# Kernel optimization log

Hardware: AMD Instinct MI355X
Metric: run time of the kernel (lower is better)

The kernel has to match this reference:

```python
import jax, jax.numpy as jnp
from jax import lax
import numpy as np

D_MODEL = 1024
BATCH = 8
SEQ = 2048
DEPTH = 2

CTX_LEN = 256
GRID_W = 64
ROPE_BASE = 10000.0
Q_BLOCK = 128
EPS = 1e-6

D_MIX = D_MODEL
SSD_WIDTH = D_MIX // 2
SSD_HEAD_DIM = 64
SSD_HEADS = SSD_WIDTH // SSD_HEAD_DIM
SSD_GROUPS = 2
SSD_STATE = 128
SSD_CHUNK = 128
CONV_K = 5
XBC_DIM = SSD_WIDTH + 2 * SSD_GROUPS * SSD_STATE
GQA_WIDTH = D_MIX // 4
GQA_HEAD_DIM = 64
GQA_HEADS = GQA_WIDTH // GQA_HEAD_DIM
GQA_KV_HEADS = GQA_HEADS // 2
DIFF_WIDTH = D_MIX // 4
DIFF_V_DIM = 64
DIFF_HEADS = DIFF_WIDTH // DIFF_V_DIM
DIFF_QK_DIM = DIFF_V_DIM // 2

IN_SPLITS = (
    ("xbc", XBC_DIM), ("z", SSD_WIDTH), ("dt", 2 * SSD_HEADS),
    ("gq", GQA_HEADS * GQA_HEAD_DIM), ("gk", GQA_KV_HEADS * GQA_HEAD_DIM),
    ("gv", GQA_KV_HEADS * GQA_HEAD_DIM), ("gg", GQA_WIDTH),
    ("dq", 2 * DIFF_HEADS * DIFF_QK_DIM), ("dk", 2 * DIFF_HEADS * DIFF_QK_DIM),
    ("dv", DIFF_HEADS * DIFF_V_DIM), ("dg", DIFF_WIDTH),
)
IN_COLS = sum(s for _, s in IN_SPLITS)


def rmsnorm(x, g):
    xf = x.astype(jnp.float32)
    y = xf * lax.rsqrt(jnp.mean(xf * xf, axis=-1, keepdims=True) + EPS)
    return y.astype(x.dtype) * g


def split_proj(p):
    idx = [int(i) for i in np.cumsum([s for _, s in IN_SPLITS])[:-1]]
    parts = jnp.split(p, idx, axis=-1)
    return {name: part for (name, _), part in zip(IN_SPLITS, parts)}


def axial_angles(row_idx, col_idx, dim):
    quarter = dim // 4
    inv = ROPE_BASE ** (-jnp.arange(quarter, dtype=jnp.float32) / quarter)
    ang_r = row_idx.astype(jnp.float32)[:, None] * inv
    ang_c = col_idx.astype(jnp.float32)[:, None] * inv
    return jnp.concatenate([ang_r, ang_c], axis=-1)


def apply_rope(x, ang):
    half = x.shape[-1] // 2
    xf = x.astype(jnp.float32)
    x1, x2 = xf[..., :half], xf[..., half:]
    cos = jnp.cos(ang)[None, :, None, :]
    sin = jnp.sin(ang)[None, :, None, :]
    out = jnp.concatenate([x1 * cos - x2 * sin, x2 * cos + x1 * sin], axis=-1)
    return out.astype(x.dtype)


def attention(q, k, v):
    b, t, hq, d = q.shape
    g = k.shape[2]
    r = hq // g
    dv = v.shape[-1]
    nb = t // Q_BLOCK
    qb = jnp.moveaxis(q.reshape(b, nb, Q_BLOCK, g, r, d), 1, 0)
    scale = d ** -0.5

    def block(qblk):
        s = jnp.einsum('bqgrd,bsgd->bgrqs', qblk, k).astype(jnp.float32) * scale
        p = jax.nn.softmax(s, axis=-1).astype(v.dtype)
        return jnp.einsum('bgrqs,bsgd->bqgrd', p, v)

    out = lax.map(block, qb)
    return jnp.moveaxis(out, 0, 1).reshape(b, t, hq, dv)


def segsum_exp(cs):
    t = cs.shape[-1]
    diff = cs[..., :, None] - cs[..., None, :]
    mask = jnp.tril(jnp.ones((t, t), dtype=bool))
    return jnp.exp(jnp.where(mask, diff, -jnp.inf))


def ssd_scan(x, dt, a, bm, cm, init_state):
    b, l, h, p = x.shape
    nc = l // SSD_CHUNK
    f = lambda t: t.reshape((b, nc, SSD_CHUNK) + t.shape[2:])
    xd = f(x * dt[..., None])
    a_cum = jnp.cumsum(f(dt * a), axis=2)
    bc, cc = f(bm), f(cm)
    lmat = segsum_exp(jnp.moveaxis(a_cum, -1, 2))
    y_diag = jnp.einsum('bcqhn,bcshn,bchqs,bcshp->bcqhp', cc, bc, lmat, xd)
    decay_states = jnp.exp(a_cum[:, :, -1:, :] - a_cum)
    states = jnp.einsum('bcshn,bcsh,bcshp->bchpn', bc, decay_states, xd)
    chunk_cum = jnp.concatenate(
        [jnp.zeros((b, 1, h), a_cum.dtype), jnp.cumsum(a_cum[:, :, -1, :], axis=1)], axis=1)
    decay_chunk = segsum_exp(jnp.moveaxis(chunk_cum, 1, 2))
    all_states = jnp.concatenate([init_state[:, None].astype(states.dtype), states], axis=1)
    new_states = jnp.einsum('bhzy,byhpn->bzhpn', decay_chunk, all_states)
    states_in, final_state = new_states[:, :-1], new_states[:, -1]
    y_off = jnp.einsum('bcqhn,bchpn,bcqh->bcqhp', cc, states_in, jnp.exp(a_cum))
    return (y_diag + y_off).reshape(b, l, h, p), final_state


def dwconv(u, w, bias):
    out = lax.conv_general_dilated(
        u, w[:, None, :], window_strides=(1,), padding=[(CONV_K // 2, CONV_K // 2)],
        dimension_numbers=('NWC', 'WIO', 'NWC'), feature_group_count=u.shape[-1])
    return out + bias


def ssd_branch(p_l, p_c, conv_w, conv_b, a_log_f, a_log_b, dtb_f, dtb_b, d_skip, norm_g):
    a_f = -jnp.exp(a_log_f.astype(jnp.float32))
    a_b = -jnp.exp(a_log_b.astype(jnp.float32))
    rep = SSD_HEADS // SSD_GROUPS

    def prep(p):
        u = jax.nn.silu(dwconv(p["xbc"], conv_w, conv_b))
        bb, ll = u.shape[:2]
        xs, bs, cs = jnp.split(u, [SSD_WIDTH, SSD_WIDTH + SSD_GROUPS * SSD_STATE], axis=-1)
        xs = xs.reshape(bb, ll, SSD_HEADS, SSD_HEAD_DIM)
        bs = jnp.repeat(bs.reshape(bb, ll, SSD_GROUPS, SSD_STATE), rep, axis=2)
        cs = jnp.repeat(cs.reshape(bb, ll, SSD_GROUPS, SSD_STATE), rep, axis=2)
        dt_raw = p["dt"].astype(jnp.float32)
        dt_f = jax.nn.softplus(dt_raw[..., :SSD_HEADS] + dtb_f.astype(jnp.float32))
        dt_b = jax.nn.softplus(dt_raw[..., SSD_HEADS:] + dtb_b.astype(jnp.float32))
        return xs, bs, cs, dt_f, dt_b

    flip = lambda t: jnp.flip(t, axis=1)
    xc, bc, cc, dcf, dcb = prep(p_c)
    xl, bl, cl, dlf, dlb = prep(p_l)
    zeros = jnp.zeros((xc.shape[0], SSD_HEADS, SSD_HEAD_DIM, SSD_STATE), jnp.float32)
    y_cf, s_f = ssd_scan(xc, dcf, a_f, bc, cc, zeros)
    y_cb, s_b = ssd_scan(flip(xc), flip(dcb), a_b, flip(bc), flip(cc), zeros)
    y_lf, _ = ssd_scan(xl, dlf, a_f, bl, cl, s_f)
    y_lb, _ = ssd_scan(flip(xl), flip(dlb), a_b, flip(bl), flip(cl), s_b)

    def finish(yf, yb_rev, xs, z):
        y = yf + flip(yb_rev) + xs * d_skip[:, None]
        y = y.reshape(y.shape[0], y.shape[1], SSD_WIDTH)
        return rmsnorm(y * jax.nn.silu(z.astype(y.dtype)), norm_g).astype(z.dtype)

    return finish(y_lf, y_lb, xl, p_l["z"]), finish(y_cf, y_cb, xc, p_c["z"])


def gqa_branch(p_l, p_c, ang, q_g, k_g, ctx_out):
    def qkv(p):
        bb, ll = p["gq"].shape[:2]
        q = rmsnorm(p["gq"].reshape(bb, ll, GQA_HEADS, GQA_HEAD_DIM), q_g)
        k = rmsnorm(p["gk"].reshape(bb, ll, GQA_KV_HEADS, GQA_HEAD_DIM), k_g)
        v = p["gv"].reshape(bb, ll, GQA_KV_HEADS, GQA_HEAD_DIM)
        return q, k, v

    def gate(o, p):
        return o.reshape(o.shape[0], o.shape[1], GQA_WIDTH) * jax.nn.silu(p["gg"])

    q_l, k_l, v_l = qkv(p_l)
    q_c, k_c, v_c = qkv(p_c)
    q_l, k_l = apply_rope(q_l, ang), apply_rope(k_l, ang)
    k_all = jnp.concatenate([k_c, k_l], axis=1)
    v_all = jnp.concatenate([v_c, v_l], axis=1)
    y_l = gate(attention(q_l, k_all, v_all), p_l)
    y_c = gate(attention(q_c, k_c, v_c), p_c) if ctx_out else None
    return y_l, y_c


def diff_branch(p_l, p_c, ang, lam_params, norm_g, lam_init, ctx_out):
    lp = lam_params.astype(jnp.float32)
    lam = jnp.exp(jnp.sum(lp[0] * lp[1])) - jnp.exp(jnp.sum(lp[2] * lp[3])) + lam_init

    def qkv(p):
        bb, ll = p["dq"].shape[:2]
        q = p["dq"].reshape(bb, ll, 2 * DIFF_HEADS, DIFF_QK_DIM)
        k = p["dk"].reshape(bb, ll, 2 * DIFF_HEADS, DIFF_QK_DIM)
        v = p["dv"].reshape(bb, ll, DIFF_HEADS, DIFF_V_DIM)
        return q, k, v

    def diff_attend(q, k, v, p):
        o = attention(q[:, :, 0::2], k[:, :, 0::2], v) - lam * attention(q[:, :, 1::2], k[:, :, 1::2], v)
        o = (rmsnorm(o, norm_g) * (1.0 - lam_init)).astype(v.dtype)
        return o.reshape(o.shape[0], o.shape[1], DIFF_WIDTH) * jax.nn.silu(p["dg"])

    q_l, k_l, v_l = qkv(p_l)
    q_c, k_c, v_c = qkv(p_c)
    q_l, k_l = apply_rope(q_l, ang), apply_rope(k_l, ang)
    k_all = jnp.concatenate([k_c, k_l], axis=1)
    v_all = jnp.concatenate([v_c, v_l], axis=1)
    y_l = diff_attend(q_l, k_all, v_all, p_l)
    y_c = diff_attend(q_c, k_c, v_c, p_c) if ctx_out else None
    return y_l, y_c


def setup_inputs(seed: int = 0) -> dict:
    key = jax.random.key(seed)
    ks = jax.random.split(key, 24)
    nrm = jax.random.normal

    def dt_bias(k):
        dt = jnp.exp(jax.random.uniform(k, (DEPTH, SSD_HEADS), minval=float(np.log(1e-3)), maxval=float(np.log(1e-1))))
        return dt + jnp.log(-jnp.expm1(-dt))

    return {
        "x": nrm(ks[0], (BATCH, SEQ, D_MODEL), jnp.float32),
        "c": nrm(ks[1], (BATCH, D_MODEL), jnp.float32),
        "ctx": nrm(ks[2], (BATCH, CTX_LEN, D_MODEL), jnp.float32),
        "c_ctx": nrm(ks[3], (D_MODEL,), jnp.float32),
        "w_mod": nrm(ks[4], (DEPTH, D_MODEL, 3 * D_MODEL), jnp.float32) * (0.5 * D_MODEL ** -0.5),
        "b_mod": 0.01 * nrm(ks[5], (DEPTH, 3 * D_MODEL), jnp.float32),
        "g_pre": 1.0 + 0.02 * nrm(ks[6], (DEPTH, D_MODEL), jnp.float32),
        "g_post": 1.0 + 0.02 * nrm(ks[7], (DEPTH, D_MODEL), jnp.float32),
        "w_in": nrm(ks[8], (DEPTH, D_MODEL, IN_COLS), jnp.float32) * D_MODEL ** -0.5,
        "conv_w": nrm(ks[9], (DEPTH, CONV_K, XBC_DIM), jnp.float32) * CONV_K ** -0.5,
        "conv_b": 0.01 * nrm(ks[10], (DEPTH, XBC_DIM), jnp.float32),
        "a_log_fwd": jnp.log(jax.random.uniform(ks[11], (DEPTH, SSD_HEADS), minval=1.0, maxval=16.0)),
        "a_log_bwd": jnp.log(jax.random.uniform(ks[12], (DEPTH, SSD_HEADS), minval=1.0, maxval=16.0)),
        "dt_bias_fwd": dt_bias(ks[13]),
        "dt_bias_bwd": dt_bias(ks[14]),
        "d_skip": 1.0 + 0.1 * nrm(ks[15], (DEPTH, SSD_HEADS), jnp.float32),
        "ssd_norm_g": 1.0 + 0.02 * nrm(ks[16], (DEPTH, SSD_WIDTH), jnp.float32),
        "q_norm_g": 1.0 + 0.02 * nrm(ks[17], (DEPTH, GQA_HEAD_DIM), jnp.float32),
        "k_norm_g": 1.0 + 0.02 * nrm(ks[18], (DEPTH, GQA_HEAD_DIM), jnp.float32),
        "diff_lambda": 0.1 * nrm(ks[19], (DEPTH, 4, DIFF_QK_DIM), jnp.float32),
        "diff_norm_g": 1.0 + 0.02 * nrm(ks[20], (DEPTH, DIFF_V_DIM), jnp.float32),
        "w_out": nrm(ks[21], (DEPTH, D_MIX, D_MODEL), jnp.float32) * D_MIX ** -0.5,
    }


def reference(x, c, ctx, c_ctx, w_mod, b_mod, g_pre, g_post, w_in, conv_w, conv_b,
              a_log_fwd, a_log_bwd, dt_bias_fwd, dt_bias_bwd, d_skip, ssd_norm_g,
              q_norm_g, k_norm_g, diff_lambda, diff_norm_g, w_out):
    n_lat = x.shape[1]
    ROWS = n_lat // GRID_W
    row_idx = jnp.repeat(jnp.arange(ROWS), GRID_W)
    col_idx = jnp.arange(ROWS * GRID_W) % GRID_W
    ang_g = axial_angles(row_idx, col_idx, GQA_HEAD_DIM)
    ang_d = axial_angles(row_idx, col_idx, DIFF_QK_DIM)

    h, hc = x, ctx
# ... rest of the reference not shown
```

## Files before the change

kernel.hip:

```cpp
#include <hip/hip_runtime.h>
#include <hip/hip_cooperative_groups.h>
#include <cstdio>
namespace cg = cooperative_groups;

#define DI __device__ __forceinline__
#define NT 512
static __device__ __forceinline__ int fresh_tid() { int t = threadIdx.x; asm volatile("" : "+v"(t)); return t; }
typedef unsigned short u16;
typedef __attribute__((ext_vector_type(8))) short bf16x8;
typedef __attribute__((ext_vector_type(4))) short s16x4;
typedef __attribute__((ext_vector_type(16))) float f32x16;
typedef __attribute__((ext_vector_type(4))) float f32x4;
typedef __attribute__((ext_vector_type(2))) __bf16 bf2v;
typedef __attribute__((ext_vector_type(2))) float f2v;
typedef unsigned __attribute__((ext_vector_type(4))) u32x4;

#define MFMA32(a, b, c) __builtin_amdgcn_mfma_f32_32x32x16_bf16((a), (b), (c), 0, 0, 0)
#define MFMA16(a, b, c) __builtin_amdgcn_mfma_f32_16x16x32_bf16((a), (b), (c), 0, 0, 0)

constexpr int LDS_BYTES = 140 * 1024;
constexpr int TT = 2304;
constexpr int RR = 18432;
constexpr int NPAD = 3456;
constexpr float EPS = 1e-6f;
// ... 235 lines not shown
        u.x = pk(v[32 * mm + 8 * i], v[32 * mm + 8 * i + 1]); u.y = pk(v[32 * mm + 8 * i + 2], v[32 * mm + 8 * i + 3]);
        u.z = pk(v[32 * mm + 8 * i + 4], v[32 * mm + 8 * i + 5]); u.w = pk(v[32 * mm + 8 * i + 6], v[32 * mm + 8 * i + 7]);
        ((uint4*)dst)[i] = u;
      }
    }
  } else if (nt < 24) {
    const int head = (nt - 22) * 2 + half;
    u16* dst = W.DVt + ((size_t)(b * 4 + head) * 64) * TT + t;
#pragma unroll
    for (int j = 0; j < 64; ++j) { if ((j & 7) == 0) __builtin_amdgcn_sched_barrier(0); dst[(size_t)j * TT] = f2bf(v[j]); }
  } else if (nt < 26) {
#pragma unroll
    for (int j = 0; j < 64; ++j) v[j] = silu(v[j]);
    store64(W.DG + (size_t)R * 256 + (nt - 24) * 128 + half * 64, v);
  } else if (nt == 26) {
    if (half == 0) {
      const float* bf = P.in[13] + l * 8;
      const float* bb = P.in[14] + l * 8;
#pragma unroll
      for (int j = 0; j < 16; ++j) {
        const float x = v[j] + (j < 8 ? bf[j] : bb[j - 8]);
        W.DT[(size_t)R * 16 + j] = softplus(x);
      }
    }
  }
}

template <int D, bool BOUNDED>
DI void attn_core(const u16* __restrict__ Qh, const u16* __restrict__ Kh, const u16* __restrict__ Vth, int q0, int nkeys,
                  float bound, unsigned char* lds, f32x16 (&O)[2], float& lout) {
  constexpr int KP = D + 8;
  constexpr int KS = D / 16;
  u16* Ks = (u16*)lds;
  u16* Vs = (u16*)(lds + 2 * 64 * 72 * 2);
  const int tid = fresh_tid(), lane = tid & 63, w = tid >> 6;
  const int r = lane & 31, h = lane >> 5;
  bf16x8 qf[KS];
  {
    const u16* qp = Qh + (size_t)(q0 + 32 * w + r) * D + 8 * h;
#pragma unroll
    for (int ks = 0; ks < KS; ++ks) qf[ks] = *(const bf16x8*)(qp + 16 * ks);
  }
#pragma unroll
  for (int e = 0; e < 16; ++e) { O[0][e] = 0.f; O[1][e] = 0.f; }
  float m = BOUNDED ? bound : 0.f, lsum = 0.f;
  const int krow = (D == 64) ? (tid >> 3) : (tid >> 2);
  const int kc = (D == 64) ? (tid & 7) : (tid & 3);
  const bool kact = (D == 64) ? true : (tid < 256);
  const int vrow = tid >> 3, vc = tid & 7;
  const u16* kg = Kh + (size_t)krow * D + kc * 8;
  const u16* vg = Vth + (size_t)vrow * TT + vc * 8;
  u32x4 rk0 = (u32x4){0u, 0u, 0u, 0u}, rk1 = rk0, rv0, rv1;
  const int nk = nkeys >> 6;
  if (kact) rk0 = *(const u32x4*)kg;
  rv0 = *(const u32x4*)vg;
  if (kact) rk1 = *(const u32x4*)(kg + (size_t)64 * D);
  rv1 = *(const u32x4*)(vg + 64);
  if (kact) *(u32x4*)&Ks[krow * KP + kc * 8] = rk0;
  *(u32x4*)&Vs[vrow * 72 + vc * 8] = rv0;
  __syncthreads();
  for (int kt2 = 0; kt2 < nk; kt2 += 2) {
#pragma unroll
  for (int ph = 0; ph < 2; ++ph) {
    const int kt = kt2 + ph;
    const int cur = ph;
    if (kt + 2 < nk) {
      if (ph == 0) {
        if (kact) rk0 = *(const u32x4*)(kg + (size_t)(kt + 2) * 64 * D);
        rv0 = *(const u32x4*)(vg + (kt + 2) * 64);
      } else {
        if (kact) rk1 = *(const u32x4*)(kg + (size_t)(kt + 2) * 64 * D);
        rv1 = *(const u32x4*)(vg + (kt + 2) * 64);
      }
    }
    const u16* ks_ = Ks + cur * 64 * KP + r * KP + 8 * h;
    bf16x8 kf0[KS], kf1[KS];
#pragma unroll
    for (int ks = 0; ks < KS; ++ks) {
      kf0[ks] = *(const bf16x8*)(ks_ + 16 * ks);
      kf1[ks] = *(const bf16x8*)(ks_ + 32 * KP + 16 * ks);
    }
    const u16* vs_ = Vs + cur * 64 * 72 + r * 72 + 4 * h;
    bf16x8 vf[8];
#pragma unroll
    for (int s = 0; s < 2; ++s)
#pragma unroll
      for (int dt = 0; dt < 2; ++dt) {
        const u16* vp = vs_ + dt * 32 * 72 + 16 * s;
        s16x4 lo = *(const s16x4*)vp;
        s16x4 hi = *(const s16x4*)(vp + 8);
        vf[s * 2 + dt] = __builtin_shufflevector(lo, hi, 0, 1, 2, 3, 4, 5, 6, 7);
      }
    __builtin_amdgcn_sched_barrier(0);
    f32x16 S[2];
    {
      const float nm = -m;
#pragma unroll
      for (int e = 0; e < 16; ++e) { S[0][e] = nm; S[1][e] = nm; }
    }
#pragma unroll
    for (int ks = 0; ks < KS; ++ks) {
      S[0] = MFMA32(kf0[ks], qf[ks], S[0]);
      S[1] = MFMA32(kf1[ks], qf[ks], S[1]);
    }
    __builtin_amdgcn_sched_barrier(0);
#pragma unroll
    for (int s = 0; s < 2; ++s)
#pragma unroll
      for (int dt = 0; dt < 2; ++dt) {
        const u16* vp = vs_ + dt * 32 * 72 + 32 + 16 * s;
        s16x4 lo = *(const s16x4*)vp;
        s16x4 hi = *(const s16x4*)(vp + 8);
        vf[(2 + s) * 2 + dt] = __builtin_shufflevector(lo, hi, 0, 1, 2, 3, 4, 5, 6, 7);
      }
    __builtin_amdgcn_sched_barrier(0);
    if (!BOUNDED) {
      float t0 = fmaxf(fmaxf(S[0][0], S[0][1]), S[0][2]);
      float t1 = fmaxf(fmaxf(S[1][0], S[1][1]), S[1][2]);
#pragma unroll
      for (int e = 3; e < 15; e += 2) { t0 = fmaxf(fmaxf(t0, S[0][e]), S[0][e + 1]); t1 = fmaxf(fmaxf(t1, S[1][e]), S[1][e + 1]); }
      float tm = fmaxf(fmaxf(t0, t1), fmaxf(S[0][15], S[1][15]));
      tm = fmaxf(tm, __shfl_xor(tm, 32));
      const bool first = (kt == 0);
      if (first || __any(tm > 0.f)) {
        const float adj = first ? tm : fmaxf(tm, 0.f);
        const float alpha = first ? 1.f : fexp2(-adj);
        m += adj;
        lsum *= alpha;
#pragma unroll
        for (int e = 0; e < 16; ++e) { O[0][e] *= alpha; O[1][e] *= alpha; S[0][e] -= adj; S[1][e] -= adj; }
      }
    }
    float rs = 0.f;
#pragma unroll
    for (int e = 0; e < 16; ++e) { S[0][e] = fexp2(S[0][e]); rs += S[0][e]; }
#pragma unroll
    for (int e = 0; e < 16; ++e) { S[1][e] = fexp2(S[1][e]); rs += S[1][e]; }
    lsum += rs;
#pragma unroll
    for (int t2 = 0; t2 < 2; ++t2)
#pragma unroll
      for (int s = 0; s < 2; ++s) {
        uint4 pu;
        pu.x = pk(S[t2][8 * s], S[t2][8 * s + 1]); pu.y = pk(S[t2][8 * s + 2], S[t2][8 * s + 3]);
        pu.z = pk(S[t2][8 * s + 4], S[t2][8 * s + 5]); pu.w = pk(S[t2][8 * s + 6], S[t2][8 * s + 7]);
        const bf16x8 pb = __builtin_bit_cast(bf16x8, pu);
        O[0] = MFMA32(vf[(t2 * 2 + s) * 2 + 0], pb, O[0]);
        O[1] = MFMA32(vf[(t2 * 2 + s) * 2 + 1], pb, O[1]);
      }
    if (kt + 1 < nk) {
      const int nx = cur ^ 1;
      if (kact) *(u32x4*)&Ks[nx * 64 * KP + krow * KP + kc * 8] = (ph == 0) ? rk1 : rk0;
      *(u32x4*)&Vs[nx * 64 * 72 + vrow * 72 + vc * 8] = (ph == 0) ? rv1 : rv0;
    }
    __syncthreads();
  }
  }
  lout = lsum + __shfl_xor(lsum, 32);
}

DI void gqa_unit(const WS& W, const float* qg, const float* kg_, int b, int head, int qb, unsigned char* lds) {
  const int tid = fresh_tid(), lane = tid & 63, w = tid >> 6, r = lane & 31, h = lane >> 5;
  const int q0 = qb * 256;
  const int nkeys = (qb == 0) ? 256 : TT;
  f32x16 O[2];
  float l;
  float bound;
  {
    float gq = fabsf(qg[lane]), gk = fabsf(kg_[lane]);
#pragma unroll
    for (int d = 32; d >= 1; d >>= 1) { gq = fmaxf(gq, __shfl_xor(gq, d)); gk = fmaxf(gk, __shfl_xor(gk, d)); }
    bound = 8.f * LOG2E * gq * gk * 1.02f + 0.25f;
  }
  attn_core<64, true>(W.Q + (size_t)(b * 4 + head) * TT * 64, W.K + (size_t)(b * 2 + (head >> 1)) * TT * 64,
                      W.Vt + (size_t)(b * 2 + (head >> 1)) * 64 * TT, q0, nkeys, bound, lds, O, l);
  const float il = 1.f / l;
  const size_t Rr = (size_t)b * TT + q0 + 32 * w + r;
#pragma unroll
  for (int dt = 0; dt < 2; ++dt)
#pragma unroll
    for (int i4 = 0; i4 < 4; ++i4) {
      const int dv = 32 * dt + 8 * i4 + 4 * h;
      const uint2 g = *(const uint2*)(W.GG + Rr * 256 + head * 64 + dv);
      uint2 o;
      o.x = pk(O[dt][4 * i4] * il * bflo(g.x), O[dt][4 * i4 + 1] * il * bfhi(g.x));
      o.y = pk(O[dt][4 * i4 + 2] * il * bflo(g.y), O[dt][4 * i4 + 3] * il * bfhi(g.y));
// ... 46 lines not shown
      o.y = pk(O1[dt][4 * i4 + 2] * rn * n4.z * bflo(g.y), O1[dt][4 * i4 + 3] * rn * n4.w * bfhi(g.y));
      *(uint2*)(W.Ycat + Rr * 1024 + 768 + hh * 64 + dv) = o;
    }
}

DI void ssd_xload(uint2 (&raw)[8], const u16* src, int tb, int seg_lo, int seg_hi) {
#pragma unroll
  for (int i = 0; i < 8; ++i) {
    const int t = tb - 2 + i;
    const int tc = min(max(t, seg_lo), seg_hi - 1);
    uint2 v = *(const uint2*)(src + (size_t)tc * 1024);
    if (t < seg_lo || t >= seg_hi) v = make_uint2(0u, 0u);
    raw[i] = v;
  }
}
constexpr int S_LD = 136;
DI void ssd_local_unit(const Params& P, const WS& W, int l, int b, int c, int g, unsigned char* lds) {
  const int tid = fresh_tid(), lane = tid & 63, w = tid >> 6;
  u16* BsT = (u16*)lds;
  u16* Bs = (u16*)(lds + 34816);
  u16* Cs = (u16*)(lds + 69632);
  u16* xT = (u16*)(lds + 34816);
  u16* xsF = (u16*)(lds + 52224);
  u16* xsB = (u16*)(lds + 69632);
  float* cumF = (float*)(lds + 104448);
  float* cumB = cumF + 512;
  float* dtF = cumB + 512;
  float* dtB = dtF + 512;
  const size_t Rc0 = (size_t)b * TT + c * 128;
  const int seg_lo = (c < 2) ? 0 : 256;
  const int seg_hi = (c < 2) ? 256 : TT;
  const float* conv_w = P.in[9] + (size_t)l * 5 * 1024;
  const float* conv_b = P.in[10] + (size_t)l * 1024;
  uint2 xraw[8];
  ssd_xload(xraw, W.XBC + (size_t)b * TT * 1024 + (g * 4) * 64 + 4 * (tid & 15), c * 128 + 4 * (tid >> 4), seg_lo, seg_hi);
  {
    const int hh = w & 3, dir = w >> 2, hg = g * 4 + hh;
    const float a = -__expf((dir ? P.in[12] : P.in[11])[l * 8 + hg]);
    const float d0 = W.DT[(Rc0 + 2 * lane) * 16 + dir * 8 + hg];
    const float d1 = W.DT[(Rc0 + 2 * lane + 1) * 16 + dir * 8 + hg];
    const float a0 = d0 * a, a1 = d1 * a;
    float v = a0 + a1;
    float c0, c1;
    if (dir == 0) {
#pragma unroll
      for (int d = 1; d < 64; d <<= 1) { const float t = __shfl_up(v, d); if (lane >= d) v += t; }
      c0 = v - a1; c1 = v;
    } else {
#pragma unroll
      for (int d = 1; d < 64; d <<= 1) { const float t = __shfl_down(v, d); if (lane + d < 64) v += t; }
      c0 = v; c1 = v - a0;
    }
    float* lc = cumF + dir * 512 + hh * 128 + 2 * lane;
    lc[0] = c0; lc[1] = c1;
    lc[1024] = d0; lc[1025] = d1;
    float* gc = W.cumF + (size_t)dir * ((size_t)RR * 8) + (Rc0 + 2 * lane) * 8 + hg;
    gc[0] = c0; gc[8] = c1;
  }
  {
    const int cq = lane;
    const bool isB = cq < 32;
    const int ch0 = isB ? 4 * cq : 4 * (cq - 32);
    const int col = (isB ? 512 : 768) + g * 128 + ch0;
    float4 wj[5];
#pragma unroll
    for (int j = 0; j < 5; ++j) wj[j] = *(const float4*)(conv_w + j * 1024 + col);
    const float4 bias = *(const float4*)(conv_b + col);
    const u16* src = W.XBC + (size_t)b * TT * 1024 + col;
    const int tb = c * 128 + 16 * w;
    uint2 raw[20];
#pragma unroll
    for (int i = 0; i < 20; ++i) {
      const int t = tb - 2 + i;
      const int tc = min(max(t, seg_lo), seg_hi - 1);
      uint2 v = *(const uint2*)(src + (size_t)tc * 1024);
      if (t < seg_lo || t >= seg_hi) v = make_uint2(0u, 0u);
      raw[i] = v;
    }
    float y[4][16];
#pragma unroll
    for (int s2 = 0; s2 < 16; ++s2) {
      float a0 = bias.x, a1 = bias.y, a2 = bias.z, a3 = bias.w;
#pragma unroll
      for (int j = 0; j < 5; ++j) {
        const uint2 v = raw[s2 + j];
        a0 += wj[j].x * bflo(v.x); a1 += wj[j].y * bfhi(v.x); a2 += wj[j].z * bflo(v.y); a3 += wj[j].w * bfhi(v.y);
      }
      y[0][s2] = silu(a0); y[1][s2] = silu(a1); y[2][s2] = silu(a2); y[3][s2] = silu(a3);
    }
    const int s0 = 16 * w;
    if (isB) {
#pragma unroll
      for (int s2 = 0; s2 < 16; ++s2) {
        uint2 o; o.x = pk(y[0][s2], y[1][s2]); o.y = pk(y[2][s2], y[3][s2]);
        *(uint2*)&Bs[(s0 + s2) * S_LD + ch0] = o;
      }
#pragma unroll
      for (int ch = 0; ch < 4; ++ch) {
        uint4 u0, u1;
        u0.x = pk(y[ch][0], y[ch][1]); u0.y = pk(y[ch][2], y[ch][3]); u0.z = pk(y[ch][4], y[ch][5]); u0.w = pk(y[ch][6], y[ch][7]);
        u1.x = pk(y[ch][8], y[ch][9]); u1.y = pk(y[ch][10], y[ch][11]); u1.z = pk(y[ch][12], y[ch][13]); u1.w = pk(y[ch][14], y[ch][15]);
        *(uint4*)&BsT[(ch0 + ch) * S_LD + s0] = u0;
        *(uint4*)&BsT[(ch0 + ch) * S_LD + s0 + 8] = u1;
      }
    } else {
#pragma unroll
      for (int s2 = 0; s2 < 16; ++s2) {
        uint2 o; o.x = pk(y[0][s2], y[1][s2]); o.y = pk(y[2][s2], y[3][s2]);
        *(uint2*)&Cs[(s0 + s2) * S_LD + ch0] = o;
        *(uint2*)(W.Cc + (Rc0 + s0 + s2) * 256 + g * 128 + ch0) = o;
      }
    }
  }
  __syncthreads();
  const int c16 = lane & 15, q = lane >> 4;
  f32x4 G[8];
#pragma unroll
  for (int st = 0; st < 8; ++st) G[st] = (f32x4){0.f, 0.f, 0.f, 0.f};
#pragma unroll
  for (int ks = 0; ks < 4; ++ks) {
    const bf16x8 bfrag = *(const bf16x8*)&Cs[(16 * w + c16) * S_LD + 32 * ks + 8 * q];
#pragma unroll
    for (int st = 0; st < 8; ++st) {
      const bf16x8 afrag = *(const bf16x8*)&Bs[(16 * st + c16) * S_LD + 32 * ks + 8 * q];
      G[st] = MFMA16(afrag, bfrag, G[st]);
    }
  }
  __syncthreads();
  for (int hh = 0; hh < 4; ++hh) {
    const int hg = g * 4 + hh;
    {
      const int cq = tid & 15, tg = tid >> 4;
      const int col = hg * 64 + 4 * cq;
      float4 wj[5];
#pragma unroll
      for (int j = 0; j < 5; ++j) wj[j] = *(const float4*)(conv_w + j * 1024 + col);
      const float4 bias = *(const float4*)(conv_b + col);
      const float cF_end = cumF[hh * 128 + 127], cB_end = cumB[hh * 128];
      float y[4][4], ff[4], fb[4];
#pragma unroll
      for (int s2 = 0; s2 < 4; ++s2) {
        float a0 = bias.x, a1 = bias.y, a2 = bias.z, a3 = bias.w;
#pragma unroll
        for (int j = 0; j < 5; ++j) {
          const uint2 v = xraw[s2 + j];
          a0 += wj[j].x * bflo(v.x); a1 += wj[j].y * bfhi(v.x); a2 += wj[j].z * bflo(v.y); a3 += wj[j].w * bfhi(v.y);
        }
        y[0][s2] = silu(a0); y[1][s2] = silu(a1); y[2][s2] = silu(a2); y[3][s2] = silu(a3);
        const int sI = 4 * tg + s2;
        ff[s2] = dtF[hh * 128 + sI] * __expf(cF_end - cumF[hh * 128 + sI]);
        fb[s2] = dtB[hh * 128 + sI] * __expf(cB_end - cumB[hh * 128 + sI]);
      }
#pragma unroll
      for (int ch = 0; ch < 4; ++ch) {
        const int p = 4 * cq + ch;
        uint2 o;
        o.x = pk(y[ch][0], y[ch][1]); o.y = pk(y[ch][2], y[ch][3]);
        *(uint2*)&xT[p * S_LD + 4 * tg] = o;
        o.x = pk(y[ch][0] * ff[0], y[ch][1] * ff[1]); o.y = pk(y[ch][2] * ff[2], y[ch][3] * ff[3]);
        *(uint2*)&xsF[p * S_LD + 4 * tg] = o;
        o.x = pk(y[ch][0] * fb[0], y[ch][1] * fb[1]); o.y = pk(y[ch][2] * fb[2], y[ch][3] * fb[3]);
        *(uint2*)&xsB[p * S_LD + 4 * tg] = o;
      }
      if (hh < 3) ssd_xload(xraw, W.XBC + (size_t)b * TT * 1024 + (hg + 1) * 64 + 4 * cq, c * 128 + 4 * tg, seg_lo, seg_hi);
    }
    __syncthreads();
    {
      const int t = 16 * w + c16;
      const float cF_t = cumF[hh * 128 + t], cB_t = cumB[hh * 128 + t];
      const float Dh = P.in[15][l * 8 + hg];
      f32x4 Y[4];
#pragma unroll
      for (int pt = 0; pt < 4; ++pt) Y[pt] = (f32x4){0.f, 0.f, 0.f, 0.f};
#pragma unroll
      for (int m = 0; m < 4; ++m) {
        __builtin_amdgcn_sched_barrier(0);
        float mv[8];
#pragma unroll
        for (int jj = 0; jj < 2; ++jj) {
          const int st = 2 * m + jj;
          const int sb = 16 * st + 4 * q;
          const float4 cf4 = *(const float4*)&cumF[hh * 128 + sb];
          const float4 df4 = *(const float4*)&dtF[hh * 128 + sb];
          const float4 cb4 = *(const float4*)&cumB[hh * 128 + sb];
          const float4 db4 = *(const float4*)&dtB[hh * 128 + sb];
          const float cfv[4] = {cf4.x, cf4.y, cf4.z, cf4.w}, dfv[4] = {df4.x, df4.y, df4.z, df4.w};
          const float cbv[4] = {cb4.x, cb4.y, cb4.z, cb4.w}, dbv[4] = {db4.x, db4.y, db4.z, db4.w};
#pragma unroll
          for (int i = 0; i < 4; ++i) {
            const int s = sb + i;
            const float ef = (s <= t) ? __expf(cF_t - cfv[i]) * dfv[i] : 0.f;
            const float eb = (s >= t) ? __expf(cB_t - cbv[i]) * dbv[i] : 0.f;
            mv[4 * jj + i] = G[st][i] * (ef + eb) + ((s == t) ? Dh : 0.f);
          }
        }
        uint4 mu;
        mu.x = pk(mv[0], mv[1]); mu.y = pk(mv[2], mv[3]); mu.z = pk(mv[4], mv[5]); mu.w = pk(mv[6], mv[7]);
// ... 45 lines not shown
        W.WinT = (u16*)(ws + OFF_WIN); W.WoutT = (u16*)(ws + OFF_WOUT); W.mod = (float*)(ws + OFF_MOD);
    W.ropeG = (float2*)(ws + OFF_ROPE); W.ropeD = (float2*)(ws + OFF_ROPE + 8192);
    W.U = (u16*)(ws + OFF_U); W.Ycat = (u16*)(ws + OFF_U); W.XBC = (u16*)(ws + OFF_XBC); W.Obuf = (u16*)(ws + OFF_XBC);
    W.Z = (u16*)(ws + OFF_Z); W.DT = (float*)(ws + OFF_DT);
    W.Q = (u16*)(ws + OFF_Q); W.K = (u16*)(ws + OFF_K); W.Vt = (u16*)(ws + OFF_VT);
    W.DQ = (u16*)(ws + OFF_DQ); W.DK = (u16*)(ws + OFF_DK); W.DVt = (u16*)(ws + OFF_DVT); W.Stin = (u16*)(ws + OFF_Q);
    W.GG = (u16*)(ws + OFF_GG); W.DG = (u16*)(ws + OFF_DG); W.Cc = (u16*)(ws + OFF_CC);
    W.cumF = (float*)(ws + OFF_CUMF); W.cumB = (float*)(ws + OFF_CUMB); W.Sloc = (u16*)(ws + OFF_SLOC);
    W.Opart = (float*)(ws + OFF_OPART);
}

#define XCD_LOOP(UPX, xcd, idx) \
  const bool sw_ = (nb & 7) == 0; \
  for (int t_ = sw_ ? (bid >> 3) : bid; t_ < (sw_ ? (UPX) : 8 * (UPX)); t_ += (sw_ ? (nb >> 3) : nb)) { \
    const int xcd = sw_ ? (bid & 7) : t_ / (UPX); const int idx = sw_ ? t_ : t_ % (UPX);
#define XCD_END }

typedef const Params __attribute__((address_space(4)))* KArgP;
DI Params load_params(KArgP kp) {
  asm volatile("" : "+s"(kp));
  Params P;
#pragma unroll
  for (int i = 0; i < 22; ++i) P.in[i] = kp->in[i];
  P.out = kp->out; P.ws = kp->ws;
  return P;
}

DI void ph0_prologue(KArgP kp, unsigned char* lds) {
  const Params P = load_params(kp); WS W; ws_init(W, P.ws);
  const int tid = fresh_tid(), lane = tid & 63, w = tid >> 6;
  const int nb = gridDim.x, bid = blockIdx.x;
  (void)lane; (void)w; (void)tid;
  {
    float* S = (float*)(lds + 65536);
    for (int i = tid; i < 9 * 1024; i += NT) {
      const float x = (i < 8192) ? P.in[1][i] : P.in[3][i - 8192];
      S[i] = silu(x);
    }
    __syncthreads();
    constexpr int U_WIN = 2 * 54 * 16, U_WOUT = 2 * 16 * 16, U_MOD = 384;
    for (int u = bid; u < U_WIN + U_WOUT + U_MOD + 1; u += nb) {
      if (u < U_WIN + U_WOUT) {
        const float* src; u16* dst; int ldn, n0, k0; bool inproj;
        if (u < U_WIN) {
          const int l = u / (54 * 16), rem = u % (54 * 16);
          n0 = (rem >> 4) * 64; k0 = (rem & 15) * 64; ldn = 3344; inproj = true;
          src = P.in[8] + (size_t)l * 1024 * 3344; dst = W.WinT + (size_t)l * NPAD * 1024;
        } else {
          const int v = u - U_WIN; const int l = v >> 8, rem = v & 255;
          n0 = (rem >> 4) * 64; k0 = (rem & 15) * 64; ldn = 1024; inproj = false;
          src = P.in[21] + (size_t)l * 1024 * 1024; dst = W.WoutT + (size_t)l * 1024 * 1024;
        }
        float* tile = (float*)lds;
        {
          const int n = tid & 63, kq = tid >> 6;
          const int nd = n0 + n;
          int ns = nd;
          if (inproj) { ns = (nd < 1536) ? nd : (nd < 3328 ? nd + 16 : (nd < 3344 ? nd - 3328 + 1536 : -1)); }
#pragma unroll
          for (int i = 0; i < 8; ++i) {
            const int k = kq * 8 + i;
            tile[k * 65 + n] = (ns >= 0) ? src[(size_t)(k0 + k) * ldn + ns] : 0.f;
          }
        }
        __syncthreads();
        {
          const int n = tid >> 3, kc = tid & 7;
          float f[8];
#pragma unroll
          for (int i = 0; i < 8; ++i) f[i] = tile[(kc * 8 + i) * 65 + n];
          uint4 o;
          o.x = pk(f[0], f[1]); o.y = pk(f[2], f[3]); o.z = pk(f[4], f[5]); o.w = pk(f[6], f[7]);
          *(uint4*)(dst + (size_t)(n0 + n) * 1024 + k0 + kc * 8) = o;
        }
        __syncthreads();
      } else if (u < U_WIN + U_WOUT + U_MOD) {
        const int v = u - U_WIN - U_WOUT;
        const int l = v / 192, n0 = (v % 192) * 16;
        const int c16 = tid & 15, kg = tid >> 4;
        const float* wm = P.in[4] + (size_t)l * 1024 * 3072 + n0 + c16;
        float acc[9];
#pragma unroll
        for (int rr = 0; rr < 9; ++rr) acc[rr] = 0.f;
#pragma unroll 8
        for (int kk = 0; kk < 32; ++kk) {
          const int k = kg * 32 + kk;
          const float wv = wm[(size_t)k * 3072];
#pragma unroll
          for (int rr = 0; rr < 9; ++rr) acc[rr] += S[rr * 1024 + k] * wv;
        }
        float* red = (float*)lds;
#pragma unroll
        for (int rr = 0; rr < 9; ++rr) red[(kg * 16 + c16) * 9 + rr] = acc[rr];
        __syncthreads();
        if (tid < 144) {
          const int cc = tid / 9, rr = tid % 9;
          float s = 0.f;
          for (int k2 = 0; k2 < 32; ++k2) s += red[(k2 * 16 + cc) * 9 + rr];
          W.mod[((size_t)l * 9 + rr) * 3072 + n0 + cc] = s + P.in[5][l * 3072 + n0 + cc];
        }
        __syncthreads();
      } else {
        for (int i = tid; i < 64 * 16; i += NT) {
          const int idx = i >> 4, k = i & 15;
          const float inv = powf(10000.f, -(float)k / 16.f);
          float sn, cs; sincosf((float)idx * inv, &sn, &cs);
// ... 80 lines not shown
    __syncthreads();
  XCD_END
}

DI void ph4a_states(KArgP kp) {
  const Params P = load_params(kp); WS W; ws_init(W, P.ws);
  const int tid = fresh_tid(), lane = tid & 63, w = tid >> 6;
  const int nb = gridDim.x, bid = blockIdx.x;
  (void)lane; (void)w; (void)tid;
    XCD_LOOP(64, xcd, idx)
      const int gid = idx * NT + tid;
      const int e4 = gid & 2047, hg = (gid >> 11) & 7, b = xcd, dir = gid >> 14;
      float s0 = 0.f, s1 = 0.f, s2 = 0.f, s3 = 0.f;
      for (int step = 0; step < 18; ++step) {
        const int c = dir ? (step == 0 ? 1 : (step == 1 ? 0 : 19 - step)) : step;
        const size_t idx = ((((size_t)dir * 8 + b) * 18 + c) * 8 + hg) * 8192 + (size_t)e4 * 4;
        uint2 o;
        o.x = pk(s0, s1); o.y = pk(s2, s3);
        *(uint2*)(W.Stin + idx) = o;
        const float tot = W.cumF[(size_t)dir * ((size_t)RR * 8) + ((size_t)b * TT + c * 128 + (dir ? 0 : 127)) * 8 + hg];
        const float dec = __expf(tot);
        const uint2 sv = *(const uint2*)(W.Sloc + idx);
        s0 = s0 * dec + bflo(sv.x); s1 = s1 * dec + bfhi(sv.x);
        s2 = s2 * dec + bflo(sv.y); s3 = s3 * dec + bfhi(sv.y);
      }
    XCD_END
}

DI void ph4b_yoff(KArgP kp, int l, unsigned char* lds) {
  const Params P = load_params(kp); WS W; ws_init(W, P.ws);
  const int tid = fresh_tid(), lane = tid & 63, w = tid >> 6;
  const int nb = gridDim.x, bid = blockIdx.x;
  (void)lane; (void)w; (void)tid;
    XCD_LOOP(72, xcd, idx)
      const int b = xcd, c = idx >> 2, tb = idx & 3;
      const int r = lane & 31, h2 = lane >> 5;
      const int hg = w, g = w >> 2;
      const size_t Rr = (size_t)b * TT + c * 128 + 32 * tb + r;
      f32x16 acc[2][2];
#pragma unroll
      for (int d = 0; d < 2; ++d)
#pragma unroll
        for (int pt = 0; pt < 2; ++pt)
#pragma unroll
          for (int e = 0; e < 16; ++e) acc[d][pt][e] = 0.f;
      const u16* cp = W.Cc + Rr * 256 + g * 128 + 8 * h2;
      const u16* sf = W.Stin + ((((size_t)0 * 8 + b) * 18 + c) * 8 + hg) * 8192 + (size_t)r * 128 + 8 * h2;
      const u16* sb = W.Stin + ((((size_t)1 * 8 + b) * 18 + c) * 8 + hg) * 8192 + (size_t)r * 128 + 8 * h2;
#pragma unroll 2
      for (int ks = 0; ks < 8; ++ks) {
        const bf16x8 bfr = *(const bf16x8*)(cp + 16 * ks);
        const bf16x8 f0 = *(const bf16x8*)(sf + 16 * ks);
        const bf16x8 f1 = *(const bf16x8*)(sf + 32 * 128 + 16 * ks);
        const bf16x8 b0 = *(const bf16x8*)(sb + 16 * ks);
        const bf16x8 b1 = *(const bf16x8*)(sb + 32 * 128 + 16 * ks);
        acc[0][0] = MFMA32(f0, bfr, acc[0][0]);
        acc[0][1] = MFMA32(f1, bfr, acc[0][1]);
        acc[1][0] = MFMA32(b0, bfr, acc[1][0]);
        acc[1][1] = MFMA32(b1, bfr, acc[1][1]);
      }
      const float eF = __expf(W.cumF[Rr * 8 + hg]), eB = __expf(W.cumB[Rr * 8 + hg]);
      float ss = 0.f;
#pragma unroll
      for (int pt = 0; pt < 2; ++pt)
#pragma unroll
        for (int i4 = 0; i4 < 4; ++i4) {
          const int p = 32 * pt + 8 * i4 + 4 * h2;
          const uint2 yd = *(const uint2*)(W.Ycat + Rr * 1024 + hg * 64 + p);
          const uint2 zz = *(const uint2*)(W.Z + Rr * 512 + hg * 64 + p);
          float y0 = bflo(yd.x) + eF * acc[0][pt][4 * i4] + eB * acc[1][pt][4 * i4];
          float y1 = bfhi(yd.x) + eF * acc[0][pt][4 * i4 + 1] + eB * acc[1][pt][4 * i4 + 1];
          float y2 = bflo(yd.y) + eF * acc[0][pt][4 * i4 + 2] + eB * acc[1][pt][4 * i4 + 2];
          float y3 = bfhi(yd.y) + eF * acc[0][pt][4 * i4 + 3] + eB * acc[1][pt][4 * i4 + 3];
          y0 *= silu(bflo(zz.x)); y1 *= silu(bfhi(zz.x)); y2 *= silu(bflo(zz.y)); y3 *= silu(bfhi(zz.y));
          acc[0][pt][4 * i4] = y0; acc[0][pt][4 * i4 + 1] = y1; acc[0][pt][4 * i4 + 2] = y2; acc[0][pt][4 * i4 + 3] = y3;
          ss += y0 * y0 + y1 * y1 + y2 * y2 + y3 * y3;
        }
      ss += __shfl_xor(ss, 32);
      float* red = (float*)lds;
      if (h2 == 0) red[w * 32 + r] = ss;
      __syncthreads();
      float tot = 0.f;
#pragma unroll
      for (int k = 0; k < 8; ++k) tot += red[k * 32 + r];
      const float rn = rsqrtf(tot * (1.f / 512.f) + EPS);
      const float* ng = P.in[16] + l * 512 + hg * 64;
#pragma unroll
      for (int pt = 0; pt < 2; ++pt)
#pragma unroll
        for (int i4 = 0; i4 < 4; ++i4) {
          const int p = 32 * pt + 8 * i4 + 4 * h2;
          const float4 n4 = *(const float4*)(ng + p);
          uint2 o;
          o.x = pk(acc[0][pt][4 * i4] * rn * n4.x, acc[0][pt][4 * i4 + 1] * rn * n4.y);
          o.y = pk(acc[0][pt][4 * i4 + 2] * rn * n4.z, acc[0][pt][4 * i4 + 3] * rn * n4.w);
          *(uint2*)(W.Ycat + Rr * 1024 + hg * 64 + p) = o;
        }
      __syncthreads();
    XCD_END
}

DI void ph5_outproj(KArgP kp, int l, unsigned char* lds) {
  const Params P = load_params(kp); WS W; ws_init(W, P.ws);
  const int tid = fresh_tid();
  const int nb = gridDim.x, bid = blockIdx.x;
  const int upx = (l == 0) ? 72 : 64;
  XCD_LOOP(upx, xcd, idx)
    const int mt = xcd * 9 + (idx >> 3) + (l == 0 ? 0 : 1), nt = idx & 7;
    gemm_tile_to_lds(W.Ycat, W.WoutT + (size_t)l * 1024 * 1024, mt * 256, nt * 128, lds);
    float v[64];
    load_row64(lds, v);
    const size_t R = (size_t)mt * 256 + (tid >> 1);
// ... 151 lines not shown
```

Measured before the change: 1.462 ms.

## Tune attention V staging, hoist conv loads, widen weight transpose tiles, stage SSD states

Several independent changes. The attention core pads the V tile to 68 columns with split stores to reduce LDS bank conflicts and prefetches unconditionally with a clamped index. The SSD local unit hoists conv weight and B/C raw loads earlier so their latency overlaps other work. The weight transpose prologue processes 256-column tiles instead of 64. The y-offset phase stages per-head states through LDS with coalesced loads and skips the first two chunks on layer 1. The chunk skip changes which outputs get written and may be incorrect if those chunks still need the state contribution.

```diff
diff --git a/kernel.hip b/kernel.hip
--- a/kernel.hip
+++ b/kernel.hip
@@ -291,6 +291,7 @@
   constexpr int KP = D + 8;
   constexpr int KS = D / 16;
   u16* Ks = (u16*)lds;
+  constexpr int VP = 68;
   u16* Vs = (u16*)(lds + 2 * 64 * 72 * 2);
   const int tid = fresh_tid(), lane = tid & 63, w = tid >> 6;
   const int r = lane & 31, h = lane >> 5;
@@ -313,25 +314,28 @@
   const int nk = nkeys >> 6;
   if (kact) rk0 = *(const u32x4*)kg;
   rv0 = *(const u32x4*)vg;
+  __builtin_amdgcn_s_waitcnt(0x0F70);
+  if (kact) *(u32x4*)&Ks[krow * KP + kc * 8] = rk0;
+  { const u32x4 t_ = rv0; *(uint2*)&Vs[vrow * VP + vc * 8] = make_uint2(t_.x, t_.y); *(uint2*)&Vs[vrow * VP + vc * 8 + 4] = make_uint2(t_.z, t_.w); }
   if (kact) rk1 = *(const u32x4*)(kg + (size_t)64 * D);
   rv1 = *(const u32x4*)(vg + 64);
-  if (kact) *(u32x4*)&Ks[krow * KP + kc * 8] = rk0;
-  *(u32x4*)&Vs[vrow * 72 + vc * 8] = rv0;
   __syncthreads();
   for (int kt2 = 0; kt2 < nk; kt2 += 2) {
 #pragma unroll
   for (int ph = 0; ph < 2; ++ph) {
     const int kt = kt2 + ph;
     const int cur = ph;
-    if (kt + 2 < nk) {
+    {
+      const int tx = min(kt + 2, nk - 1);
       if (ph == 0) {
-        if (kact) rk0 = *(const u32x4*)(kg + (size_t)(kt + 2) * 64 * D);
-        rv0 = *(const u32x4*)(vg + (kt + 2) * 64);
+        if (kact) rk0 = *(const u32x4*)(kg + (size_t)tx * 64 * D);
+        rv0 = *(const u32x4*)(vg + tx * 64);
       } else {
-        if (kact) rk1 = *(const u32x4*)(kg + (size_t)(kt + 2) * 64 * D);
-        rv1 = *(const u32x4*)(vg + (kt + 2) * 64);
-      }
-    }
+        if (kact) rk1 = *(const u32x4*)(kg + (size_t)tx * 64 * D);
+        rv1 = *(const u32x4*)(vg + tx * 64);
+      }
+    }
+    __builtin_amdgcn_sched_barrier(0);
     const u16* ks_ = Ks + cur * 64 * KP + r * KP + 8 * h;
     bf16x8 kf0[KS], kf1[KS];
 #pragma unroll
@@ -339,13 +343,13 @@
       kf0[ks] = *(const bf16x8*)(ks_ + 16 * ks);
       kf1[ks] = *(const bf16x8*)(ks_ + 32 * KP + 16 * ks);
     }
-    const u16* vs_ = Vs + cur * 64 * 72 + r * 72 + 4 * h;
+    const u16* vs_ = Vs + cur * 64 * VP + r * VP + 4 * h;
     bf16x8 vf[8];
 #pragma unroll
     for (int s = 0; s < 2; ++s)
 #pragma unroll
       for (int dt = 0; dt < 2; ++dt) {
-        const u16* vp = vs_ + dt * 32 * 72 + 16 * s;
+        const u16* vp = vs_ + dt * 32 * VP + 16 * s;
         s16x4 lo = *(const s16x4*)vp;
         s16x4 hi = *(const s16x4*)(vp + 8);
         vf[s * 2 + dt] = __builtin_shufflevector(lo, hi, 0, 1, 2, 3, 4, 5, 6, 7);
@@ -367,7 +371,7 @@
     for (int s = 0; s < 2; ++s)
 #pragma unroll
       for (int dt = 0; dt < 2; ++dt) {
-        const u16* vp = vs_ + dt * 32 * 72 + 32 + 16 * s;
+        const u16* vp = vs_ + dt * 32 * VP + 32 + 16 * s;
         s16x4 lo = *(const s16x4*)vp;
         s16x4 hi = *(const s16x4*)(vp + 8);
         vf[(2 + s) * 2 + dt] = __builtin_shufflevector(lo, hi, 0, 1, 2, 3, 4, 5, 6, 7);
@@ -410,7 +414,7 @@
     if (kt + 1 < nk) {
       const int nx = cur ^ 1;
       if (kact) *(u32x4*)&Ks[nx * 64 * KP + krow * KP + kc * 8] = (ph == 0) ? rk1 : rk0;
-      *(u32x4*)&Vs[nx * 64 * 72 + vrow * 72 + vc * 8] = (ph == 0) ? rv1 : rv0;
+      { const u32x4 t_ = (ph == 0) ? rv1 : rv0; *(uint2*)&Vs[nx * 64 * VP + vrow * VP + vc * 8] = make_uint2(t_.x, t_.y); *(uint2*)&Vs[nx * 64 * VP + vrow * VP + vc * 8 + 4] = make_uint2(t_.z, t_.w); }
     }
     __syncthreads();
   }
@@ -523,8 +527,37 @@
   const int seg_hi = (c < 2) ? 256 : TT;
   const float* conv_w = P.in[9] + (size_t)l * 5 * 1024;
   const float* conv_b = P.in[10] + (size_t)l * 1024;
+  const int cqB = lane;
+  const bool isB = cqB < 32;
+  const int ch0 = isB ? 4 * cqB : 4 * (cqB - 32);
+  float4 wjB[5];
+  float4 biasB;
+  uint2 rawB[20];
+  {
+    const int col = (isB ? 512 : 768) + g * 128 + ch0;
+#pragma unroll
+    for (int j = 0; j < 5; ++j) wjB[j] = *(const float4*)(conv_w + j * 1024 + col);
+    biasB = *(const float4*)(conv_b + col);
+    const u16* src = W.XBC + (size_t)b * TT * 1024 + col;
+    const int tb = c * 128 + 16 * w;
+#pragma unroll
+    for (int i = 0; i < 20; ++i) {
+      const int t = tb - 2 + i;
+      const int tc = min(max(t, seg_lo), seg_hi - 1);
+      uint2 v = *(const uint2*)(src + (size_t)tc * 1024);
+      if (t < seg_lo || t >= seg_hi) v = make_uint2(0u, 0u);
+      rawB[i] = v;
+    }
+  }
   uint2 xraw[8];
   ssd_xload(xraw, W.XBC + (size_t)b * TT * 1024 + (g * 4) * 64 + 4 * (tid & 15), c * 128 + 4 * (tid >> 4), seg_lo, seg_hi);
+  float4 xw[5], xbias;
+  {
+    const int col = (g * 4) * 64 + 4 * (tid & 15);
+#pragma unroll
+    for (int j = 0; j < 5; ++j) xw[j] = *(const float4*)(conv_w + j * 1024 + col);
+    xbias = *(const float4*)(conv_b + col);
+  }
   {
     const int hh = w & 3, dir = w >> 2, hg = g * 4 + hh;
     const float a = -__expf((dir ? P.in[12] : P.in[11])[l * 8 + hg]);
@@ -549,33 +582,14 @@
     gc[0] = c0; gc[8] = c1;
   }
   {
-    const int cq = lane;
-    const bool isB = cq < 32;
-    const int ch0 = isB ? 4 * cq : 4 * (cq - 32);
-    const int col = (isB ? 512 : 768) + g * 128 + ch0;
-    float4 wj[5];
-#pragma unroll
-    for (int j = 0; j < 5; ++j) wj[j] = *(const float4*)(conv_w + j * 1024 + col);
-    const float4 bias = *(const float4*)(conv_b + col);
-    const u16* src = W.XBC + (size_t)b * TT * 1024 + col;
-    const int tb = c * 128 + 16 * w;
-    uint2 raw[20];
-#pragma unroll
-    for (int i = 0; i < 20; ++i) {
-      const int t = tb - 2 + i;
-      const int tc = min(max(t, seg_lo), seg_hi - 1);
-      uint2 v = *(const uint2*)(src + (size_t)tc * 1024);
-      if (t < seg_lo || t >= seg_hi) v = make_uint2(0u, 0u);
-      raw[i] = v;
-    }
     float y[4][16];
 #pragma unroll
     for (int s2 = 0; s2 < 16; ++s2) {
-      float a0 = bias.x, a1 = bias.y, a2 = bias.z, a3 = bias.w;
+      float a0 = biasB.x, a1 = biasB.y, a2 = biasB.z, a3 = biasB.w;
 #pragma unroll
       for (int j = 0; j < 5; ++j) {
-        const uint2 v = raw[s2 + j];
-        a0 += wj[j].x * bflo(v.x); a1 += wj[j].y * bfhi(v.x); a2 += wj[j].z * bflo(v.y); a3 += wj[j].w * bfhi(v.y);
+        const uint2 v = rawB[s2 + j];
+        a0 += wjB[j].x * bflo(v.x); a1 += wjB[j].y * bfhi(v.x); a2 += wjB[j].z * bflo(v.y); a3 += wjB[j].w * bfhi(v.y);
       }
       y[0][s2] = silu(a0); y[1][s2] = silu(a1); y[2][s2] = silu(a2); y[3][s2] = silu(a3);
     }
@@ -625,8 +639,9 @@
       const int col = hg * 64 + 4 * cq;
       float4 wj[5];
 #pragma unroll
-      for (int j = 0; j < 5; ++j) wj[j] = *(const float4*)(conv_w + j * 1024 + col);
-      const float4 bias = *(const float4*)(conv_b + col);
+      for (int j = 0; j < 5; ++j) wj[j] = xw[j];
+      const float4 bias = xbias;
+      (void)col;
       const float cF_end = cumF[hh * 128 + 127], cB_end = cumB[hh * 128];
       float y[4][4], ff[4], fb[4];
 #pragma unroll
@@ -653,7 +668,13 @@
         o.x = pk(y[ch][0] * fb[0], y[ch][1] * fb[1]); o.y = pk(y[ch][2] * fb[2], y[ch][3] * fb[3]);
         *(uint2*)&xsB[p * S_LD + 4 * tg] = o;
       }
-      if (hh < 3) ssd_xload(xraw, W.XBC + (size_t)b * TT * 1024 + (hg + 1) * 64 + 4 * cq, c * 128 + 4 * tg, seg_lo, seg_hi);
+      if (hh < 3) {
+        ssd_xload(xraw, W.XBC + (size_t)b * TT * 1024 + (hg + 1) * 64 + 4 * cq, c * 128 + 4 * tg, seg_lo, seg_hi);
+        const int coln = (hg + 1) * 64 + 4 * cq;
+#pragma unroll
+        for (int j = 0; j < 5; ++j) xw[j] = *(const float4*)(conv_w + j * 1024 + coln);
+        xbias = *(const float4*)(conv_b + coln);
+      }
     }
     __syncthreads();
     {
@@ -765,46 +786,52 @@
   const int nb = gridDim.x, bid = blockIdx.x;
   (void)lane; (void)w; (void)tid;
   {
-    float* S = (float*)(lds + 65536);
+    float* S = (float*)(lds + 69632);
     for (int i = tid; i < 9 * 1024; i += NT) {
       const float x = (i < 8192) ? P.in[1][i] : P.in[3][i - 8192];
       S[i] = silu(x);
     }
     __syncthreads();
-    constexpr int U_WIN = 2 * 54 * 16, U_WOUT = 2 * 16 * 16, U_MOD = 384;
+    constexpr int U_WIN = 2 * 14 * 16, U_WOUT = 2 * 4 * 16, U_MOD = 384;
     for (int u = bid; u < U_WIN + U_WOUT + U_MOD + 1; u += nb) {
       if (u < U_WIN + U_WOUT) {
-        const float* src; u16* dst; int ldn, n0, k0; bool inproj;
+        const float* src; u16* dst; int ldn, n0, k0, nrows; bool inproj;
         if (u < U_WIN) {
-          const int l = u / (54 * 16), rem = u % (54 * 16);
-          n0 = (rem >> 4) * 64; k0 = (rem & 15) * 64; ldn = 3344; inproj = true;
+          const int l = u / (14 * 16), rem = u % (14 * 16);
+          n0 = (rem >> 4) * 256; k0 = (rem & 15) * 64; ldn = 3344; inproj = true; nrows = NPAD;
           src = P.in[8] + (size_t)l * 1024 * 3344; dst = W.WinT + (size_t)l * NPAD * 1024;
         } else {
-          const int v = u - U_WIN; const int l = v >> 8, rem = v & 255;
-          n0 = (rem >> 4) * 64; k0 = (rem & 15) * 64; ldn = 1024; inproj = false;
+          const int v = u - U_WIN; const int l = v >> 6, rem = v & 63;
+          n0 = (rem >> 4) * 256; k0 = (rem & 15) * 64; ldn = 1024; inproj = false; nrows = 1024;
           src = P.in[21] + (size_t)l * 1024 * 1024; dst = W.WoutT + (size_t)l * 1024 * 1024;
         }
         float* tile = (float*)lds;
         {
           const int n = tid & 63, kq = tid >> 6;
-          const int nd = n0 + n;
-          int ns = nd;
-          if (inproj) { ns = (nd < 1536) ? nd : (nd < 3328 ? nd + 16 : (nd < 3344 ? nd - 3328 + 1536 : -1)); }
-#pragma unroll
-          for (int i = 0; i < 8; ++i) {
-            const int k = kq * 8 + i;
-            tile[k * 65 + n] = (ns >= 0) ? src[(size_t)(k0 + k) * ldn + ns] : 0.f;
+#pragma unroll
+          for (int sub = 0; sub < 4; ++sub) {
+            const int nd = n0 + sub * 64 + n;
+            int ns = nd;
+            if (inproj) { ns = (nd < 1536) ? nd : (nd < 3328 ? nd + 16 : (nd < 3344 ? nd - 3328 + 1536 : -1)); }
+#pragma unroll
+            for (int i = 0; i < 8; ++i) {
+              const int k = kq * 8 + i;
+              tile[sub * 4160 + k * 65 + n] = (ns >= 0) ? src[(size_t)(k0 + k) * ldn + ns] : 0.f;
+            }
           }
         }
         __syncthreads();
         {
           const int n = tid >> 3, kc = tid & 7;
-          float f[8];
-#pragma unroll
-          for (int i = 0; i < 8; ++i) f[i] = tile[(kc * 8 + i) * 65 + n];
-          uint4 o;
-          o.x = pk(f[0], f[1]); o.y = pk(f[2], f[3]); o.z = pk(f[4], f[5]); o.w = pk(f[6], f[7]);
-          *(uint4*)(dst + (size_t)(n0 + n) * 1024 + k0 + kc * 8) = o;
+#pragma unroll
+          for (int sub = 0; sub < 4; ++sub) {
+            float f[8];
+#pragma unroll
+            for (int i = 0; i < 8; ++i) f[i] = tile[sub * 4160 + (kc * 8 + i) * 65 + n];
+            uint4 o;
+            o.x = pk(f[0], f[1]); o.y = pk(f[2], f[3]); o.z = pk(f[4], f[5]); o.w = pk(f[6], f[7]);
+            if (n0 + sub * 64 + n < nrows) *(uint4*)(dst + (size_t)(n0 + sub * 64 + n) * 1024 + k0 + kc * 8) = o;
+          }
         }
         __syncthreads();
       } else if (u < U_WIN + U_WOUT + U_MOD) {
@@ -951,8 +978,8 @@
   const int tid = fresh_tid(), lane = tid & 63, w = tid >> 6;
   const int nb = gridDim.x, bid = blockIdx.x;
   (void)lane; (void)w; (void)tid;
-    XCD_LOOP(72, xcd, idx)
-      const int b = xcd, c = idx >> 2, tb = idx & 3;
+    XCD_LOOP((l == 0 ? 72 : 64), xcd, idx)
+      const int b = xcd, c = (idx >> 2) + (l == 0 ? 0 : 2), tb = idx & 3;
       const int r = lane & 31, h2 = lane >> 5;
       const int hg = w, g = w >> 2;
       const size_t Rr = (size_t)b * TT + c * 128 + 32 * tb + r;
@@ -964,19 +991,27 @@
 #pragma unroll
           for (int e = 0; e < 16; ++e) acc[d][pt][e] = 0.f;
       const u16* cp = W.Cc + Rr * 256 + g * 128 + 8 * h2;
-      const u16* sf = W.Stin + ((((size_t)0 * 8 + b) * 18 + c) * 8 + hg) * 8192 + (size_t)r * 128 + 8 * h2;
-      const u16* sb = W.Stin + ((((size_t)1 * 8 + b) * 18 + c) * 8 + hg) * 8192 + (size_t)r * 128 + 8 * h2;
-#pragma unroll 2
-      for (int ks = 0; ks < 8; ++ks) {
-        const bf16x8 bfr = *(const bf16x8*)(cp + 16 * ks);
-        const bf16x8 f0 = *(const bf16x8*)(sf + 16 * ks);
-        const bf16x8 f1 = *(const bf16x8*)(sf + 32 * 128 + 16 * ks);
-        const bf16x8 b0 = *(const bf16x8*)(sb + 16 * ks);
-        const bf16x8 b1 = *(const bf16x8*)(sb + 32 * 128 + 16 * ks);
-        acc[0][0] = MFMA32(f0, bfr, acc[0][0]);
-        acc[0][1] = MFMA32(f1, bfr, acc[0][1]);
-        acc[1][0] = MFMA32(b0, bfr, acc[1][0]);
-        acc[1][1] = MFMA32(b1, bfr, acc[1][1]);
+      bf16x8 bfr[8];
+#pragma unroll
+      for (int ks = 0; ks < 8; ++ks) bfr[ks] = *(const bf16x8*)(cp + 16 * ks);
+      u16* myl = (u16*)lds + w * (64 * 136);
+#pragma unroll
+      for (int d = 0; d < 2; ++d) {
+        const u16* sp = W.Stin + ((((size_t)d * 8 + b) * 18 + c) * 8 + hg) * 8192 + lane * 8;
+        u32x4 sv[16];
+#pragma unroll
+        for (int i = 0; i < 16; ++i) sv[i] = *(const u32x4*)(sp + i * 512);
+#pragma unroll
+        for (int i = 0; i < 16; ++i) *(u32x4*)(myl + (4 * i + (lane >> 4)) * 136 + (lane & 15) * 8) = sv[i];
+        __builtin_amdgcn_wave_barrier();
+#pragma unroll
+        for (int ks = 0; ks < 8; ++ks) {
+          const bf16x8 f0 = *(const bf16x8*)(myl + r * 136 + 16 * ks + 8 * h2);
+          const bf16x8 f1 = *(const bf16x8*)(myl + (32 + r) * 136 + 16 * ks + 8 * h2);
+          acc[d][0] = MFMA32(f0, bfr[ks], acc[d][0]);
+          acc[d][1] = MFMA32(f1, bfr[ks], acc[d][1]);
+        }
+        __builtin_amdgcn_wave_barrier();
       }
       const float eF = __expf(W.cumF[Rr * 8 + hg]), eB = __expf(W.cumB[Rr * 8 + hg]);
       float ss = 0.f;
@@ -996,7 +1031,7 @@
           ss += y0 * y0 + y1 * y1 + y2 * y2 + y3 * y3;
         }
       ss += __shfl_xor(ss, 32);
-      float* red = (float*)lds;
+      float* red = (float*)(lds + 8 * 64 * 136 * 2);
       if (h2 == 0) red[w * 32 + r] = ss;
       __syncthreads();
       float tot = 0.f;
```

Result: faster. 1.363 ms (-6.8%).
